# Performance work log

Hardware: AMD Instinct MI355X
Metric: run time of the kernel (lower is better)

The kernel has to match this reference:

```python
"""Hybrid diffusion / flow-matching backbone: DEPTH post-norm (DeepNorm) layers over latent tokens
with an un-noised context prefix sharing the same layer weights.

Each layer:
  1. Parallel head-group token mixer. One combined input projection; its columns are split into
     three head groups: multi-scale pooling (PoolFormer), chunked spatial gating (gMLP) and
     grouped-query attention with q/k RMS norm and 2-D axial rotary positions. The group outputs
     are concatenated and passed through one output projection.
  2. Expert-choice routed SwiGLU mixture of experts.
Every sub-layer is adaLN modulated (shift, scale, gate) from SiLU(c) for latent tokens and from
SiLU(c_ctx) for context tokens, and uses the residual update x <- LayerNorm(alpha * x + gate * f(h)).
Context tokens only read context tokens. Latent queries attend, in one softmax, to all latent keys
and all context keys.

Inputs:  x (BATCH, SEQ, D_MODEL), c (BATCH, D_MODEL), ctx (BATCH, CTX_LEN, D_MODEL), c_ctx (D_MODEL,)
         plus per-layer weights stacked on a leading DEPTH axis.
Output:  latent stream (BATCH, SEQ, D_MODEL).
"""
import jax, jax.numpy as jnp
from jax import lax

D_MODEL = 1024
BATCH = 8
SEQ = 4096
DEPTH = 4

CTX_LEN = 256
GRID_W = 64

POOL_WIDTH = D_MODEL // 4
POOL_WINDOWS = (2, 4, 8, 16)
POOL_GROUP = POOL_WIDTH // len(POOL_WINDOWS)
SGU_WIDTH = D_MODEL // 4
SGU_HEADS = 4
SGU_HEAD_DIM = SGU_WIDTH // SGU_HEADS
SGU_CHUNK = 128
ATTN_WIDTH = D_MODEL - POOL_WIDTH - SGU_WIDTH
HEAD_DIM = 64
N_HEADS = ATTN_WIDTH // HEAD_DIM
N_KV_HEADS = 2
KV_GROUP = N_HEADS // N_KV_HEADS
KV_WIDTH = N_KV_HEADS * HEAD_DIM
Q_BLOCK = 128
ROPE_THETA = 10000.0
ROPE_AXIS_FREQS = HEAD_DIM // 4
MIX_WIDTH = POOL_WIDTH + SGU_WIDTH + ATTN_WIDTH

OFF_POOL = 0
OFF_U = OFF_POOL + POOL_WIDTH
OFF_V = OFF_U + SGU_WIDTH
OFF_Q = OFF_V + SGU_WIDTH
OFF_K = OFF_Q + ATTN_WIDTH
OFF_VAL = OFF_K + KV_WIDTH
IN_WIDTH = OFF_VAL + KV_WIDTH

N_EXPERTS = 16
EXPERT_FF = D_MODEL
EC_CAPACITY_FACTOR = 2

DN_ALPHA = (2 * DEPTH) ** 0.25
DN_BETA = (8 * DEPTH) ** -0.25
LN_EPS = 1e-6


def layer_norm(x, g=None, b=None):
    xf = x.astype(jnp.float32)
    mu = jnp.mean(xf, axis=-1, keepdims=True)
    var = jnp.mean(jnp.square(xf - mu), axis=-1, keepdims=True)
    y = (xf - mu) * lax.rsqrt(var + LN_EPS)
    if g is not None:
        y = y * g.astype(jnp.float32) + b.astype(jnp.float32)
    return y.astype(x.dtype)


def rms_norm(x, g):
    xf = x.astype(jnp.float32)
    y = xf * lax.rsqrt(jnp.mean(jnp.square(xf), axis=-1, keepdims=True) + LN_EPS)
    return (y * g.astype(jnp.float32)).astype(x.dtype)


def modulation(cond, w_mod, b_mod):
    m = jax.nn.silu(cond) @ w_mod + b_mod
    return jnp.split(m[:, None, :], 6, axis=-1)


def modulate(x, shift, scale):
    return layer_norm(x) * (1 + scale) + shift


def axial_rope(n):
    rows = n // GRID_W
    r = jnp.repeat(jnp.arange(rows, dtype=jnp.float32), GRID_W)
    col = jnp.tile(jnp.arange(GRID_W, dtype=jnp.float32), rows)
    inv = ROPE_THETA ** (-jnp.arange(ROPE_AXIS_FREQS, dtype=jnp.float32) / ROPE_AXIS_FREQS)
    ang = jnp.concatenate([r[:, None] * inv, col[:, None] * inv], axis=-1)
    return jnp.cos(ang), jnp.sin(ang)


def apply_rope(x, cos, sin):
    half = HEAD_DIM // 2
    xf = x.astype(jnp.float32)
    x1, x2 = xf[..., :half], xf[..., half:]
    cs, sn = cos[None, :, None, :], sin[None, :, None, :]
    return jnp.concatenate([x1 * cs - x2 * sn, x2 * cs + x1 * sn], axis=-1).astype(x.dtype)


def heads(z, off, n):
    return z[..., off:off + n * HEAD_DIM].reshape(z.shape[0], z.shape[1], n, HEAD_DIM)


def multiscale_pool(p, w, scale):
    L = p.shape[1]
    t = jnp.arange(L)
    outs = []
    for g, win in enumerate(POOL_WINDOWS):
        pg = p[..., g * POOL_GROUP:(g + 1) * POOL_GROUP].astype(jnp.float32)
        cs = jnp.concatenate([jnp.zeros_like(pg[:, :1]), jnp.cumsum(pg, axis=1)], axis=1)
        lo = jnp.clip(t - win // 2, 0, L)
        hi = jnp.clip(t + win // 2, 0, L)
        mean = (cs[:, hi] - cs[:, lo]) / (hi - lo).astype(jnp.float32)[None, :, None]
        outs.append((mean - pg).astype(p.dtype) @ w[g])
    return jnp.concatenate(outs, axis=-1) * scale


def spatial_gating(u, v, g, w_s, b_s):
    B, L, _ = u.shape
    shp = (B, L // SGU_CHUNK, SGU_CHUNK, SGU_HEADS, SGU_HEAD_DIM)
    uh = jax.nn.gelu(u).reshape(shp)
    vh = layer_norm(jax.nn.gelu(v).reshape(shp)) * g
    mixed = jnp.einsum('hpq,bcqhd->bcphd', w_s, vh) + b_s.T[:, :, None]
    return (uh * mixed).reshape(B, L, SGU_WIDTH)


def block_attention(q, k, v):
    B, Lq = q.shape[0], q.shape[1]
    nb = Lq // Q_BLOCK
    qb = q.reshape(B, nb, Q_BLOCK, N_KV_HEADS, KV_GROUP, HEAD_DIM).transpose(1, 0, 2, 3, 4, 5)
    scale = HEAD_DIM ** -0.5

    def one_block(qi):
        s = jnp.einsum('bqkgd,bskd->bkgqs', qi, k).astype(jnp.float32) * scale
        p = jax.nn.softmax(s, axis=-1).astype(v.dtype)
        return jnp.einsum('bkgqs,bskd->bqkgd', p, v)

    o = lax.map(one_block, qb)
    return o.transpose(1, 0, 2, 3, 4, 5).reshape(B, Lq, N_HEADS * HEAD_DIM)


def mixer_output(z, attn, pool_w, pool_scale, sgu_g, sgu_w, sgu_b, w_out):
    pool = multiscale_pool(z[..., OFF_POOL:OFF_U], pool_w, pool_scale)
    sgu = spatial_gating(z[..., OFF_U:OFF_V], z[..., OFF_V:OFF_Q], sgu_g, sgu_w, sgu_b)
    return jnp.concatenate([pool, sgu, attn], axis=-1) @ w_out


def expert_choice_moe(h, w_router, w1, w3, w2):
    B, L, D = h.shape
    cap = EC_CAPACITY_FACTOR * L // N_EXPERTS
    aff = jax.nn.softmax((h @ w_router).astype(jnp.float32), axis=-1)
    gate, idx = lax.top_k(jnp.swapaxes(aff, 1, 2), cap)
    xg = jax.vmap(lambda hb, ib: hb[ib])(h, idx)
    hid = jax.nn.silu(jnp.einsum('becd,edf->becf', xg, w1)) * jnp.einsum('becd,edf->becf', xg, w3)
    y = jnp.einsum('becf,efd->becd', hid, w2) * gate[..., None].astype(h.dtype)
    return jax.vmap(lambda ib, yb: jnp.zeros((L, D), yb.dtype).at[ib.reshape(-1)].add(yb.reshape(-1, D)))(idx, y)


def setup_inputs(seed: int = 0) -> dict:
    key = jax.random.key(seed)
    ks = jax.random.split(key, 24)
    f32 = jnp.float32

    def nrm(k, shape, std):
        return jax.random.normal(k, shape, f32) * std

    w_in = nrm(ks[6], (DEPTH, D_MODEL, IN_WIDTH), D_MODEL ** -0.5)
    w_in = w_in.at[:, :, OFF_VAL:].multiply(DN_BETA)
    return {
        "x": nrm(ks[0], (BATCH, SEQ, D_MODEL), 1.0),
        "c": nrm(ks[1], (BATCH, D_MODEL), 1.0),
        "ctx": nrm(ks[2], (BATCH, CTX_LEN, D_MODEL), 1.0),
        "c_ctx": nrm(ks[3], (D_MODEL,), 1.0),
        "w_mod": nrm(ks[4], (DEPTH, D_MODEL, 6 * D_MODEL), 0.5 * D_MODEL ** -0.5),
        "b_mod": nrm(ks[5], (DEPTH, 6 * D_MODEL), 0.02),
        "w_in": w_in,
        "pool_w": nrm(ks[7], (DEPTH, len(POOL_WINDOWS), POOL_GROUP, POOL_GROUP), POOL_GROUP ** -0.5),
        "pool_scale": 1.0 + nrm(ks[8], (DEPTH, POOL_WIDTH), 0.02),
        "sgu_g": 1.0 + nrm(ks[9], (DEPTH, SGU_HEADS, SGU_HEAD_DIM), 0.02),
        "sgu_w": nrm(ks[10], (DEPTH, SGU_HEADS, SGU_CHUNK, SGU_CHUNK), 0.5 * SGU_CHUNK ** -0.5),
        "sgu_b": 1.0 + nrm(ks[11], (DEPTH, SGU_HEADS, SGU_CHUNK), 0.02),
        "q_g": 1.0 + nrm(ks[12], (DEPTH, HEAD_DIM), 0.02),
        "k_g": 1.0 + nrm(ks[13], (DEPTH, HEAD_DIM), 0.02),
        "w_out": nrm(ks[14], (DEPTH, MIX_WIDTH, D_MODEL), DN_BETA * MIX_WIDTH ** -0.5),
        "ln1_g": 1.0 + nrm(ks[15], (DEPTH, D_MODEL), 0.02),
        "ln1_b": nrm(ks[16], (DEPTH, D_MODEL), 0.02),
        "w_router": nrm(ks[17], (DEPTH, D_MODEL, N_EXPERTS), D_MODEL ** -0.5),
        "w1": nrm(ks[18], (DEPTH, N_EXPERTS, D_MODEL, EXPERT_FF), D_MODEL ** -0.5),
        "w3": nrm(ks[19], (DEPTH, N_EXPERTS, D_MODEL, EXPERT_FF), D_MODEL ** -0.5),
        "w2": nrm(ks[20], (DEPTH, N_EXPERTS, EXPERT_FF, D_MODEL), DN_BETA * EXPERT_FF ** -0.5),
        "ln2_g": 1.0 + nrm(ks[21], (DEPTH, D_MODEL), 0.02),
        "ln2_b": nrm(ks[22], (DEPTH, D_MODEL), 0.02),
    }


def reference(x, c, ctx, c_ctx, w_mod, b_mod, w_in, pool_w, pool_scale, sgu_g, sgu_w, sgu_b,
              q_g, k_g, w_out, ln1_g, ln1_b, w_router, w1, w3, w2, ln2_g, ln2_b):
    B, S, _ = x.shape
    cos, sin = axial_rope(S)
    xc = ctx
    for l in range(DEPTH):
        last = l == DEPTH - 1
        sh1, sc1, g1, sh2, sc2, g2 = modulation(c, w_mod[l], b_mod[l])
        csh1, csc1, cg1, csh2, csc2, cg2 = modulation(c_ctx[None, :], w_mod[l], b_mod[l])

        hl = modulate(x, sh1, sc1)
        hc = modulate(xc, csh1, csc1)
        zl = hl @ w_in[l]
        zc_kv = hc @ w_in[l][:, OFF_K:]
        kc = rms_norm(zc_kv[..., :KV_WIDTH].reshape(B, -1, N_KV_HEADS, HEAD_DIM), k_g[l])
        vc = zc_kv[..., KV_WIDTH:].reshape(B, -1, N_KV_HEADS, HEAD_DIM)

        ql = apply_rope(rms_norm(heads(zl, OFF_Q, N_HEADS), q_g[l]), cos, sin)
        kl = apply_rope(rms_norm(heads(zl, OFF_K, N_KV_HEADS), k_g[l]), cos, sin)
        vl = heads(zl, OFF_VAL, N_KV_HEADS)
        attn_l = block_attention(ql, jnp.concatenate([kl, kc], axis=1), jnp.concatenate([vl, vc], axis=1))
        yl = mixer_output(zl, attn_l, pool_w[l], pool_scale[l], sgu_g[l], sgu_w[l], sgu_b[l], w_out[l])

        if not last:
            zc = hc @ w_in[l][:, :OFF_K]
            qc = rms_norm(heads(zc, OFF_Q, N_HEADS), q_g[l])
            attn_c = block_attention(qc, kc, vc)
            yc = mixer_output(zc, attn_c, pool_w[l], pool_scale[l], sgu_g[l], sgu_w[l], sgu_b[l], w_out[l])
            xc = layer_norm(DN_ALPHA * xc + cg1 * yc, ln1_g[l], ln1_b[l])
            mc = expert_choice_moe(modulate(xc, csh2, csc2), w_router[l], w1[l], w3[l], w2[l])
            xc = layer_norm(DN_ALPHA * xc + cg2 * mc, ln2_g[l], ln2_b[l])

        x = layer_norm(DN_ALPHA * x + g1 * yl, ln1_g[l], ln1_b[l])
        ml = expert_choice_moe(modulate(x, sh2, sc2), w_router[l], w1[l], w3[l], w2[l])
        x = layer_norm(DN_ALPHA * x + g2 * ml, ln2_g[l], ln2_b[l])
    return x
```

## Files before the change

### kernel.hip

```cpp
#include <hip/hip_runtime.h>
#include <cstdio>
#include <cstdint>

#ifndef MK_PER_PHASE
#define MK_PER_PHASE 0
#endif

namespace pg8 {
#define PG8_LAS __attribute__((address_space(3)))
typedef unsigned short bf16_t;
typedef short bf16x8 __attribute__((ext_vector_type(8)));
typedef float f32x4 __attribute__((ext_vector_type(4)));
typedef unsigned u32x4 __attribute__((ext_vector_type(4)));
constexpr int BM = 256, BK = 64, HALF = 128, HTB = HALF * BK * 2  , STAGE_BYTES = 8 * HTB, NXCD = 8, WGM = 8;

__host__ __device__ __forceinline__ int lds_byte(int r, int c) { const int st = (r >> 4) * 2 + (c >> 5), rr = r & 15, cc = c & 31, ob = rr * 64 + cc * 2; return st * 1024 + (ob ^ (((ob >> 9) & 1) << 5)); }
__host__ __device__ __forceinline__ void stage_rc(int b, int& R, int& C) { const int st = b / 1024, sb = b % 1024, swz = sb ^ (((sb >> 9) & 1) << 5); R = (st >> 1) * 16 + swz / 64; C = (st & 1) * 32 + (swz % 64) / 2; }
__host__ __device__ __forceinline__ int perm32(int rho) { const int n = rho >> 4, i = rho & 15; return 8 * (i >> 2) + 4 * n + (i & 3); }

struct Unit { int pm, pn, e; };

__device__ __forceinline__ void xcd_remap(int& wgid, int nwg) { const int q = nwg / NXCD, r = nwg % NXCD, xcd = wgid % NXCD, off = wgid / NXCD; wgid = (xcd < r ? xcd * (q + 1) : r * (q + 1) + (xcd - r) * q) + off; }

struct DenseOrder {
// ... 479 lines not shown
    if (threadIdx.x == 0) (void)xb_add(&bar[XB_XCNT(b.x)], 1u);
    return b;
}
__device__ __forceinline__ void xcd_barrier_complete(unsigned* bar, unsigned x, unsigned& nloc, unsigned& nx) {
    const unsigned G = gridDim.x * gridDim.y * gridDim.z;
    unsigned sum, cnt, mine, sp = 0u;
    for (;;) {
        sum = 0u; cnt = 0u; mine = 0u;
#pragma unroll
        for (unsigned j = 0; j < 16; ++j) { const unsigned c = xb_ld(&bar[XB_XCNT(j)]); sum += c; cnt += (c > 0u) ? 1u : 0u; mine = (j == x) ? c : mine; }
        if (sum == G) break;
        __builtin_amdgcn_s_sleep(1);
        if ((++sp & 255u) == 0u) { if (xb_ld(&bar[XB_TMO])) break; if (sp > XB_SPIN_CAP) { atomicAdd(&bar[XB_TMO], 1u); break; } }
    }
    nloc = mine > 0u ? mine : 1u; nx = cnt > 0u ? cnt : 1u;
}
__device__ __forceinline__ void xcd_barrier(const XcdBarrier& b) {
    asm volatile("s_waitcnt vmcnt(0)" ::: "memory");
    __syncthreads();
    if (threadIdx.x == 0) {
        unsigned* bar = b.bar;
        __builtin_amdgcn_s_waitcnt(0);
        unsigned nloc = b.st[0], nx = b.st[1];
        if (nloc == 0u) { xcd_barrier_complete(bar, b.x, nloc, nx); b.st[0] = nloc; b.st[1] = nx; }
        const unsigned old = xb_add(&bar[XB_XSUB(b.x)], 1u);
        const unsigned gen = old / nloc;
        if (old + 1u == (gen + 1u) * nloc) {
            __builtin_amdgcn_fence(__ATOMIC_RELEASE, "agent");
            asm volatile("s_waitcnt vmcnt(0)" ::: "memory");
            const unsigned og = xb_add(&bar[XB_TOP], 1u);
            const unsigned tg = og / nx;
            if (og + 1u == (tg + 1u) * nx) xb_add(&bar[XB_TOPGEN], 1u);
            else XB_SPIN(xb_ld(&bar[XB_TOPGEN]) == tg, bar);
            __builtin_amdgcn_fence(__ATOMIC_ACQUIRE, "agent");
            xb_add(&bar[XB_XGEN(b.x)], 1u);
            asm volatile("s_waitcnt vmcnt(0)" ::: "memory");
        } else {
            XB_SPIN(xb_ld(&bar[XB_XGEN(b.x)]) == gen, bar);
            __builtin_amdgcn_fence(__ATOMIC_ACQUIRE, "agent");
            asm volatile("s_waitcnt vmcnt(0)" ::: "memory");
        }
    }
    __syncthreads();
}

struct Args { const float* in[23]; float* out; unsigned char* ws; int ph_lo, ph_hi; };
struct Frame {
    LAS unsigned char* lds;
    int tid, lane, wave, vcu, G;
    const float* const* in;
    float* out; unsigned char* ws;
};
__device__ __forceinline__ void frame_ids(Frame& F) { int t = threadIdx.x; asm volatile("" : "+v"(t)); F.tid = t; F.lane = t & 63; F.wave = __builtin_amdgcn_readfirstlane(t >> 6); }
__device__ __forceinline__ float wave_sum(float v) {
#pragma unroll
    for (int o = 1; o < 64; o <<= 1) v += __shfl_xor(v, o);
    return v;
}
__device__ __forceinline__ void row_ln(f32x4 (&v)[4]) {
    float s = 0.f;
#pragma unroll
    for (int j = 0; j < 4; ++j) s += (v[j].x + v[j].y) + (v[j].z + v[j].w);
    const float mean = wave_sum(s) * (1.f / D); float s2 = 0.f;
#pragma unroll
    for (int j = 0; j < 4; ++j) { v[j] = v[j] - mean; s2 += (v[j].x * v[j].x + v[j].y * v[j].y) + (v[j].z * v[j].z + v[j].w * v[j].w); }
    const float rstd = 1.f / sqrtf(wave_sum(s2) * (1.f / D) + LN_EPS);
#pragma unroll
    for (int j = 0; j < 4; ++j) v[j] = v[j] * rstd;
}
__device__ __forceinline__ void row_load(f32x4 (&v)[4], const float* p, int lane) {
    const GAS f32x4* r = (const GAS f32x4*)p + lane;
#pragma unroll
    for (int j = 0; j < 4; ++j) v[j] = r[64 * j];
}
__device__ __forceinline__ void row_store(const f32x4 (&v)[4], float* p, int lane) {
    GAS f32x4* r = (GAS f32x4*)p + lane;
#pragma unroll
    for (int j = 0; j < 4; ++j) r[64 * j] = v[j];
}
__device__ __forceinline__ void row_store_bf16(const f32x4 (&v)[4], bf16* p, int lane) {
    GAS v2u* o = (GAS v2u*)p + lane;
#pragma unroll
    for (int j = 0; j < 4; ++j) { v2u w; w.x = pk2(v[j].x, v[j].y); w.y = pk2(v[j].z, v[j].w); o[64 * j] = w; }
}
__device__ __forceinline__ void row_load_bf16(f32x4 (&v)[4], const bf16* p, int lane) {
    const GAS v2u* r = (const GAS v2u*)p + lane;
#pragma unroll
    for (int j = 0; j < 4; ++j) { const v2u w = r[64 * j]; v[j] = (f32x4){bflo(w.x), bfhi(w.x), bflo(w.y), bfhi(w.y)}; }
}
__device__ __forceinline__ int tok_cond(int tok) { return tok < TLAT ? (tok >> 12) : NBATCH; }
__device__ __forceinline__ const float* x_input_row(const Frame& F, int tok) { return tok < TLAT ? F.in[0] + (size_t)tok * D : F.in[2] + (size_t)(tok - TLAT) * D; }

__device__ const double ROPE_INV[16] = {1.0, 0.5623413251903491, 0.31622776601683794, 0.1778279410038923, 0.1, 0.05623413251903491, 0.03162277660168379, 0.01778279410038923,
    0.01, 0.005623413251903491, 0.0031622776601683794, 0.0017782794100389228, 0.001, 0.0005623413251903491, 0.00031622776601683794, 0.00017782794100389227};
__device__ __forceinline__ void sincos_small(double a, double& s, double& c) {
    const double k = rint(a * 0.15915494309189535);
    double r = fma(-k, 6.283185307179586, a); r = fma(-k, 2.4492935982947064e-16, r);
    const double x = r * 0.125, x2 = x * x;
    double sn = x * (1.0 + x2 * (-1.0 / 6 + x2 * (1.0 / 120 + x2 * (-1.0 / 5040 + x2 * (1.0 / 362880 + x2 * (-1.0 / 39916800))))));
    double cs = 1.0 + x2 * (-0.5 + x2 * (1.0 / 24 + x2 * (-1.0 / 720 + x2 * (1.0 / 40320 + x2 * (-1.0 / 3628800 + x2 * (1.0 / 479001600))))));
#pragma unroll
    for (int i = 0; i < 3; ++i) { const double s2 = 2.0 * sn * cs, c2 = 1.0 - 2.0 * sn * sn; sn = s2; cs = c2; }
    s = sn; c = cs;
}
__device__ __forceinline__ void p0_transpose_item(const float* W, int K, int N, bf16* WT, int kb, int nb, int drow0, LAS float* scr, int lane) {
    const int k0 = 64 * kb, n0 = 32 * nb;
#pragma unroll 8
    for (int i = 0; i < 32; ++i) { const int kk = 2 * i + (lane >> 5); scr[kk * 33 + (lane & 31)] = W[(size_t)(k0 + kk) * N + n0 + (lane & 31)]; }
    LDS_WAIT(); asm volatile("" ::: "memory");
    const int c = lane & 7;
// ... 146 lines not shown
              const int j0 = 16 * jb + 4 * fq; const f32x4 sc = *(const GAS f32x4*)(F.in[8] + (size_t)l * 256 + g * 64 + j0);
              v2u ow; ow.x = pk2(acc[0] * sc.x, acc[1] * sc.y); ow.y = pk2(acc[2] * sc.z, acc[3] * sc.w);
              *(GAS v2u*)(MIX + (size_t)(tok0 + p) * D + g * 64 + j0) = ow; } }
    }
    { bf16* Q = (bf16*)(F.ws + WS_Q); bf16* KB = (bf16*)(F.ws + WS_K); bf16* VB = (bf16*)(F.ws + WS_V);
      const float* COS = (const float*)(F.ws + WS_COS); const float* SIN = (const float*)(F.ws + WS_SIN);
      const int tt = (tid & 255) >> 3, sub = tid & 7; const int tok = tok0 + 32 * qt + tt; const int pos = pos0 + 32 * qt + tt;
      const size_t kvrow = (size_t)b * KVROWS + (isctx ? SEQ + pos : pos);
      f32x4 cs0 = (f32x4){1.f, 1.f, 1.f, 1.f}, cs1 = cs0, sn0 = (f32x4){0.f, 0.f, 0.f, 0.f}, sn1 = sn0;
      if (!isctx) { const GAS f32x4* cp = (const GAS f32x4*)(COS + (size_t)pos * 32 + 8 * (sub & 3)); const GAS f32x4* sp = (const GAS f32x4*)(SIN + (size_t)pos * 32 + 8 * (sub & 3));
          cs0 = cp[0]; cs1 = cp[1]; sn0 = sp[0]; sn1 = sp[1]; }
      const float cs[8] = {cs0.x, cs0.y, cs0.z, cs0.w, cs1.x, cs1.y, cs1.z, cs1.w}; const float sn[8] = {sn0.x, sn0.y, sn0.z, sn0.w, sn1.x, sn1.y, sn1.z, sn1.w};
#pragma unroll 1
      for (int ps = (kv_only ? 4 : 0); ps < 5; ++ps) {
          const int hs = 2 * ps + (tid >> 8);
          const bool isq = hs < 8;
          const int col = (isq ? OFF_Q + hs * 64 : OFF_K + (hs - 8) * 64) + 8 * sub;
          const v4u w = *(const GAS v4u*)(Z + (size_t)tok * INW + col);
          float x[8] = {bflo(w.x), bfhi(w.x), bflo(w.y), bfhi(w.y), bflo(w.z), bfhi(w.z), bflo(w.w), bfhi(w.w)};
          float ss = 0.f;
#pragma unroll
          for (int e = 0; e < 8; ++e) ss += x[e] * x[e];
          ss += __shfl_xor(ss, 1); ss += __shfl_xor(ss, 2); ss += __shfl_xor(ss, 4);
          const float r = 1.f / sqrtf(ss * (1.f / 64.f) + LN_EPS);
          const float* gp = (isq ? F.in[12] : F.in[13]) + (size_t)l * 64 + 8 * sub;
          float y[8], o[8];
#pragma unroll
          for (int e = 0; e < 8; ++e) y[e] = x[e] * r * gp[e];
#pragma unroll
          for (int e = 0; e < 8; ++e) { const float pr = __shfl_xor(y[e], 4); o[e] = (sub < 4) ? (y[e] * cs[e] - pr * sn[e]) : (y[e] * cs[e] + pr * sn[e]); }
          if (isq) {
#pragma unroll
              for (int e = 0; e < 8; ++e) o[e] *= 0.18033688011112042f;
          }
          v4u ow; ow.x = pk2(o[0], o[1]); ow.y = pk2(o[2], o[3]); ow.z = pk2(o[4], o[5]); ow.w = pk2(o[6], o[7]);
          if (isq) *(GAS v4u*)(Q + (size_t)tok * 512 + hs * 64 + 8 * sub) = ow;
          else *(GAS v4u*)(KB + kvrow * 128 + (hs - 8) * 64 + 8 * sub) = ow;
      }
      { const int t2 = tid >> 4, part = tid & 15; const int tk = tok0 + 32 * qt + t2; const int ps2 = pos0 + 32 * qt + t2;
        const size_t kr = (size_t)b * KVROWS + (isctx ? SEQ + ps2 : ps2);
        *(GAS v4u*)(VB + kr * 128 + 8 * part) = *(const GAS v4u*)(Z + (size_t)tk * INW + OFF_VAL + 8 * part); }
    }
    __syncthreads();
}

__device__ __forceinline__ void pf_rows(Frame& F, int l, bool last) {
    frame_ids(F);
    const float* MOD = (const float*)(F.ws + WS_MOD) + (size_t)l * NCOND * MODW;
    float* XB = (float*)(F.ws + WS_X); bf16* H = (bf16*)(F.ws + WS_H); const bf16* Y = (const bf16*)(F.ws + WS_Y); float* AFF = (float*)(F.ws + WS_AFF);
    LAS float* wrT = (LAS float*)(F.lds);
    { const float* wr = F.in[17] + (size_t)l * D * NEXP;
      for (int i = F.tid; i < D * NEXP; i += NWAVES * 64) { const int k = i >> 4, e = i & 15; wrT[e * D + k] = wr[i]; } }
    __syncthreads();
    const GAS f32x4* g1p = (const GAS f32x4*)(F.in[15] + (size_t)l * D) + F.lane; const GAS f32x4* b1p = (const GAS f32x4*)(F.in[16] + (size_t)l * D) + F.lane;
    const int gw = F.vcu * NWAVES + F.wave, NGW = F.G * NWAVES; const int ntok = last ? TLAT : TTOK;
    for (int tok = gw; tok < ntok; tok += NGW) {
        f32x4 v[4], y[4];
        row_load(v, l == 0 ? x_input_row(F, tok) : XB + (size_t)tok * D, F.lane);
        row_load_bf16(y, Y + (size_t)tok * D, F.lane);
        const float* md = MOD + (size_t)tok_cond(tok) * MODW;
        { const GAS f32x4* gp = (const GAS f32x4*)(md + 2 * D) + F.lane;
#pragma unroll
          for (int j = 0; j < 4; ++j) v[j] = v[j] * DN_ALPHA + gp[64 * j] * y[j]; }
        row_ln(v);
#pragma unroll
        for (int j = 0; j < 4; ++j) v[j] = v[j] * g1p[64 * j] + b1p[64 * j];
        row_store(v, XB + (size_t)tok * D, F.lane);
        row_ln(v);
        { const GAS f32x4* sh = (const GAS f32x4*)(md + 3 * D) + F.lane; const GAS f32x4* sc = (const GAS f32x4*)(md + 4 * D) + F.lane;
#pragma unroll
          for (int j = 0; j < 4; ++j) v[j] = v[j] * (sc[64 * j] + 1.0f) + sh[64 * j]; }
        row_store_bf16(v, H + (size_t)tok * D, F.lane);
        float lgm = -3.0e38f;
#pragma unroll 1
        for (int e = 0; e < NEXP; ++e) { float a = 0.f;
#pragma unroll
            for (int j = 0; j < 4; ++j) { const f32x4 w = *(const LAS f32x4*)(wrT + e * D + 256 * j + 4 * F.lane); a += (v[j].x * w.x + v[j].y * w.y) + (v[j].z * w.z + v[j].w * w.w); }
            a = wave_sum(a); lgm = (F.lane == e) ? a : lgm; }
        float mx = lgm;
#pragma unroll
        for (int o = 1; o < 16; o <<= 1) mx = fmaxf(mx, __shfl_xor(mx, o));
        const float ex = (F.lane < NEXP) ? expf(lgm - mx) : 0.f; float sum = ex;
#pragma unroll
        for (int o = 1; o < 16; o <<= 1) sum += __shfl_xor(sum, o);
        const float mine = ex / sum;
        if (F.lane < NEXP) AFF[(size_t)tok * NEXP + F.lane] = mine;
    }
    __syncthreads();
}

__device__ __forceinline__ void pg_item(Frame& F, int s, int e) {
    const float* AFF = (const float*)(F.ws + WS_AFF); int* ROWIDX = (int*)(F.ws + WS_ROWIDX); float* GATE = (float*)(F.ws + WS_GATE); int* INV = (int*)(F.ws + WS_INV);
    const bool isctx = s >= NBATCH; const int n = isctx ? CTXL : SEQ, cap = isctx ? CAP_C : CAP_L;
    const int tok0 = isctx ? TLAT + (s - NBATCH) * CTXL : s * SEQ;
    const int sbase = isctx ? NBATCH * CAP_L + (s - NBATCH) * CAP_C : s * CAP_L;
    LAS unsigned* hist = (LAS unsigned*)(F.lds);
    LAS unsigned* sel = (LAS unsigned*)(F.lds + 1024);
    LAS unsigned* wtot = (LAS unsigned*)(F.lds + 1088);
    const int tid = F.tid, lane = F.lane;
    unsigned bits[8];
#pragma unroll
    for (int i = 0; i < 8; ++i) { const int idx = 8 * tid + i; bits[i] = idx < n ? __builtin_bit_cast(unsigned, AFF[(size_t)(tok0 + idx) * NEXP + e]) : 0u; }
    unsigned prefix = 0u, krem = (unsigned)cap;
#pragma unroll 1
    for (int pass = 0; pass < 4; ++pass) {
        const int shift = 24 - 8 * pass;
        if (tid < 256) hist[tid] = 0u;
        __syncthreads();
#pragma unroll
        for (int i = 0; i < 8; ++i) { const bool valid = (8 * tid + i) < n; const bool match = (pass == 0) ? true : ((bits[i] >> (shift + 8)) == prefix);
            if (valid && match) __hip_atomic_fetch_add(&hist[(bits[i] >> shift) & 255u], 1u, __ATOMIC_RELAXED, __HIP_MEMORY_SCOPE_WORKGROUP); }
        __syncthreads();
        if (tid < 64) {
            unsigned c[4]; unsigned tot = 0u;
#pragma unroll
            for (int j = 0; j < 4; ++j) { c[j] = hist[255 - 4 * lane - j]; tot += c[j]; }
            unsigned incl = tot;
#pragma unroll
            for (int o = 1; o < 64; o <<= 1) { const unsigned t = __shfl_up(incl, o); if (lane >= o) incl += t; }
            unsigned run = incl - tot;
#pragma unroll
            for (int j = 0; j < 4; ++j) { if (run < krem && run + c[j] >= krem) { sel[0] = (unsigned)(255 - 4 * lane - j); sel[1] = krem - run; } run += c[j]; }
        }
        __syncthreads();
        prefix = (prefix << 8) | sel[0]; krem = sel[1];
        __syncthreads();
    }
    const unsigned thr = prefix;
    unsigned loc = 0u;
#pragma unroll
    for (int i = 0; i < 8; ++i) { const bool valid = (8 * tid + i) < n; loc += (valid && bits[i] > thr) ? 1u : 0u; loc += (valid && bits[i] == thr) ? 0x10000u : 0u; }
    unsigned incl = loc;
#pragma unroll
    for (int o = 1; o < 64; o <<= 1) { const unsigned t = __shfl_up(incl, o); if (lane >= o) incl += t; }
    if (lane == 63) wtot[F.wave] = incl;
    __syncthreads();
    unsigned before = incl - loc;
#pragma unroll
    for (int w = 0; w < NWAVES; ++w) before += (w < F.wave) ? wtot[w] : 0u;
#pragma unroll
    for (int i = 0; i < 8; ++i) { const int idx = 8 * tid + i;
        if (idx < n) { const unsigned g = before & 0xffffu, q = before >> 16; const bool gt = bits[i] > thr, eq = bits[i] == thr;
            int slot = -1;
            if (gt) slot = (int)(g + (q < krem ? q : krem)); else if (eq && q < krem) slot = (int)(g + q);
            const int tok = tok0 + idx;
            if (slot >= 0) { ROWIDX[(size_t)e * EROWS + sbase + slot] = tok; GATE[(size_t)e * EROWS + sbase + slot] = __builtin_bit_cast(float, bits[i]); }
            INV[(size_t)tok * NEXP + e] = slot >= 0 ? sbase + slot : -1;
            before += gt ? 1u : 0u; before += eq ? 0x10000u : 0u; } }
    __syncthreads();
}

__device__ __forceinline__ void pj_rows(Frame& F, int l, bool last) {
    frame_ids(F);
    const float* MOD = (const float*)(F.ws + WS_MOD) + (size_t)l * NCOND * MODW;
    float* XB = (float*)(F.ws + WS_X); bf16* H = (bf16*)(F.ws + WS_H); const bf16* YE = (const bf16*)(F.ws + WS_YEXP); const int* INV = (const int*)(F.ws + WS_INV);
    const GAS f32x4* g2p = (const GAS f32x4*)(F.in[21] + (size_t)l * D) + F.lane; const GAS f32x4* b2p = (const GAS f32x4*)(F.in[22] + (size_t)l * D) + F.lane;
    const int gw = F.vcu * NWAVES + F.wave, NGW = F.G * NWAVES; const int ntok = last ? TLAT : TTOK;
    for (int tok = gw; tok < ntok; tok += NGW) {
        const int invv = INV[(size_t)tok * NEXP + (F.lane & 15)];
        f32x4 ml[4];
#pragma unroll
        for (int j = 0; j < 4; ++j) ml[j] = (f32x4){0.f, 0.f, 0.f, 0.f};
#pragma unroll
        for (int e = 0; e < NEXP; ++e) { const int slot = __builtin_amdgcn_readlane(invv, e);
            if (slot >= 0) { f32x4 y[4]; row_load_bf16(y, YE + ((size_t)e * EROWS + slot) * D, F.lane);
#pragma unroll
                for (int j = 0; j < 4; ++j) ml[j] = ml[j] + y[j]; } }
        f32x4 v[4]; row_load(v, XB + (size_t)tok * D, F.lane);
        const float* md = MOD + (size_t)tok_cond(tok) * MODW;
        { const GAS f32x4* gp = (const GAS f32x4*)(md + 5 * D) + F.lane;
#pragma unroll
          for (int j = 0; j < 4; ++j) v[j] = v[j] * DN_ALPHA + gp[64 * j] * ml[j]; }
        row_ln(v);
#pragma unroll
        for (int j = 0; j < 4; ++j) v[j] = v[j] * g2p[64 * j] + b2p[64 * j];
        if (last) { row_store(v, F.out + (size_t)tok * D, F.lane); }
        else {
            row_store(v, XB + (size_t)tok * D, F.lane);
            row_ln(v);
            const float* mdn = md + (size_t)NCOND * MODW;
            const GAS f32x4* sh = (const GAS f32x4*)(mdn) + F.lane; const GAS f32x4* sc = (const GAS f32x4*)(mdn + D) + F.lane;
#pragma unroll
            for (int j = 0; j < 4; ++j) v[j] = v[j] * (sc[64 * j] + 1.0f) + sh[64 * j];
            row_store_bf16(v, H + (size_t)tok * D, F.lane);
        }
    }
}

constexpr int NPHASE = 2 + 9 * DEPTH;
__global__ void __launch_bounds__(NWAVES * 64, 2) fwd_kernel(Args args) {
    extern __shared__ __attribute__((aligned(16))) unsigned char lds[];
    Frame F;
    F.lds = (LAS unsigned char*)lds;
    F.tid = threadIdx.x; F.lane = F.tid & 63; F.wave = __builtin_amdgcn_readfirstlane(F.tid >> 6);
    F.G = gridDim.x; { const int bx = blockIdx.x; F.vcu = (F.G % 8 == 0) ? (bx % 8) * (F.G / 8) + bx / 8 : bx; }
    F.in = args.in; F.out = args.out; F.ws = args.ws;
    volatile LAS unsigned* MISC = (volatile LAS unsigned*)(F.lds + MISC_OFF);
    for (int u = F.tid; u < (LDS_BYTES - LDSCTL_OFF) / 4; u += NWAVES * 64) ((LAS unsigned*)(F.lds + LDSCTL_OFF))[u] = 0u;
    __syncthreads();
    XcdBarrier bar; bar.bar = (unsigned*)(args.ws + WS_CTL) + CW_BAR; bar.x = 0; bar.st = nullptr;
#if !MK_PER_PHASE
    bar = xcd_barrier_post((unsigned*)(args.ws + WS_CTL) + CW_BAR, MISC + 8);
#endif
    const int lo = args.ph_lo, hi = args.ph_hi;
#define IN(k) (lo <= (k) && (k) < hi)
#if MK_PER_PHASE
#define SEAM(k) do { } while (0)
#else
#define SEAM(k) do { if (IN((k) + 1)) xcd_barrier(bar); } while (0)
#endif
    if (IN(0)) { p0_prologue(F); SEAM(0); }
    if (IN(1)) { p1_mod_rows(F); SEAM(1); }
#pragma unroll 1
    for (int l = 0; l < DEPTH; ++l) {
        const int pb = 2 + 9 * l; const bool last = (l == DEPTH - 1);
        if (IN(pb + 0)) {
            pg8::DenseOrder S; S.A = (const bf16*)(F.ws + WS_H); S.Bt = (const bf16*)(F.ws + WS_WIN) + (size_t)l * INW * D; S.K = D; S.nN = INW / 256; S.G = F.G; S.c = (int)blockIdx.x;
            if (last) { S.nM = TLAT / 256; S.extra_pm0 = TLAT / 256; S.n_extra = TCTX / 256; S.extra_pn = 5; } else { S.nM = TTOK / 256; S.extra_pm0 = 0; S.n_extra = 0; S.extra_pn = 0; }
            S.nwg = S.nM * S.nN;
            pg8::EpiBf16Plain E{(bf16*)(F.ws + WS_Z), INW};
            pg8::gemm_phase<pg8::EpiBf16Plain, pg8::DenseOrder, true>(F.lds + RING_OFF, S, E);
            SEAM(pb + 0);
        }
        if (IN(pb + 1)) {
            frame_ids(F);
            const int nlat = (TLAT / 128) * 4, nall = (TTOK / 128) * 4;
            for (int it = F.vcu; it < nall; it += F.G) pc_item(F, l, it >> 2, it & 3, last && it >= nlat);
            SEAM(pb + 1);
        }
        if (IN(pb + 2)) {
            const attn_body::bf16* Q = (const attn_body::bf16*)(F.ws + WS_Q); const attn_body::bf16* KB = (const attn_body::bf16*)(F.ws + WS_K); const attn_body::bf16* VB = (const attn_body::bf16*)(F.ws + WS_V);
            attn_body::bf16* MIX = (attn_body::bf16*)(F.ws + WS_MIX);
            const int nun = last ? 1024 : 1024 + 64;
            for (int L = F.vcu; L < nun; L += F.G) {
                if (L < 1024) { const int i = L >> 8, v = L & 255, x = v >> 5, j = v & 31; const int b = x, kvh = i >> 1, h = kvh * 4 + (j & 3), qb = (i & 1) * 8 + (j >> 2);
                    attn_body::attn_unit<8>(Q + ((size_t)b * SEQ + qb * 256) * 512 + h * 64, KB + (size_t)b * KVROWS * 128 + kvh * 64, VB + (size_t)b * KVROWS * 128 + kvh * 64,
                                            MIX + ((size_t)b * SEQ + qb * 256) * D + 512 + h * 64, KVROWS / 64, (char*)lds + RING_OFF); }
                else { const int c = L - 1024, b = c >> 3, h = c & 7, kvh = h >> 2;
                    attn_body::attn_unit<8>(Q + ((size_t)TLAT + b * CTXL) * 512 + h * 64, KB + ((size_t)b * KVROWS + SEQ) * 128 + kvh * 64, VB + ((size_t)b * KVROWS + SEQ) * 128 + kvh * 64,
                                            MIX + ((size_t)TLAT + b * CTXL) * D + 512 + h * 64, CTXL / 64, (char*)lds + RING_OFF); }
            }
            SEAM(pb + 2);
        }
        if (IN(pb + 3)) {
            pg8::DenseOrder S; S.A = (const bf16*)(F.ws + WS_MIX); S.Bt = (const bf16*)(F.ws + WS_WOUT) + (size_t)l * D * D; S.K = D; S.nN = D / 256; S.G = F.G; S.c = (int)blockIdx.x;
            S.nM = (last ? TLAT : TTOK) / 256; S.extra_pm0 = 0; S.n_extra = 0; S.extra_pn = 0; S.nwg = S.nM * S.nN;
            pg8::EpiBf16Plain E{(bf16*)(F.ws + WS_Y), D};
            pg8::gemm_phase<pg8::EpiBf16Plain, pg8::DenseOrder, true>(F.lds + RING_OFF, S, E);
            SEAM(pb + 3);
        }
        if (IN(pb + 4)) { pf_rows(F, l, last); SEAM(pb + 4); }
        if (IN(pb + 5)) {
            frame_ids(F);
            const int nit = (last ? NBATCH : 2 * NBATCH) * NEXP;
            for (int it = F.vcu; it < nit; it += F.G) pg_item(F, it >> 4, it & 15);
            SEAM(pb + 5);
        }
        if (IN(pb + 6)) {
            pg8::MoeOrder<true> S; S.A = (const bf16*)(F.ws + WS_H); S.Bt = (const bf16*)(F.ws + WS_W13) + (size_t)l * NEXP * 2 * D * D; S.rowidx = (const int*)(F.ws + WS_ROWIDX);
            S.K = D; S.nRT = last ? 16 : 17; S.nPN = 8; S.ERP = EROWS; S.BRP = 2 * D; S.nwg = NEXP * S.nRT * S.nPN; S.G = F.G; S.c = (int)blockIdx.x;
            pg8::EpiSwiglu E{(bf16*)(F.ws + WS_HID), EROWS};
            pg8::gemm_phase<pg8::EpiSwiglu, pg8::MoeOrder<true>, true>(F.lds + RING_OFF, S, E);
            SEAM(pb + 6);
        }
        if (IN(pb + 7)) {
            pg8::MoeOrder<false> S; S.A = (const bf16*)(F.ws + WS_HID); S.Bt = (const bf16*)(F.ws + WS_W2) + (size_t)l * NEXP * D * D; S.rowidx = nullptr;
            S.K = D; S.nRT = last ? 16 : 17; S.nPN = 4; S.ERP = EROWS; S.BRP = D; S.nwg = NEXP * S.nRT * S.nPN; S.G = F.G; S.c = (int)blockIdx.x;
            pg8::EpiGate E{(bf16*)(F.ws + WS_YEXP), (const float*)(F.ws + WS_GATE), EROWS};
            pg8::gemm_phase<pg8::EpiGate, pg8::MoeOrder<false>, true>(F.lds + RING_OFF, S, E);
            SEAM(pb + 7);
        }
        if (IN(pb + 8)) { pj_rows(F, l, last); if (!last) SEAM(pb + 8); }
    }
#undef IN
#undef SEAM
}

extern "C" void kernel_launch(void* const* d_in, const int* in_sizes, int n_in, void* d_out, int out_size, void* d_ws, size_t ws_size, hipStream_t stream) {
    static int grid = 0;
    if (grid == 0) {
        if (n_in != 23 || in_sizes[0] != TLAT * D || out_size != TLAT * D || ws_size < WS_END) { fprintf(stderr, "kernel_launch: unexpected shapes / workspace (n_in %d, ws %zu); nothing launched\n", n_in, ws_size); grid = -1; return; }
        int dev = 0, cus = 0, per_cu = 0;
        if (hipGetDevice(&dev) != hipSuccess || hipDeviceGetAttribute(&cus, hipDeviceAttributeMultiprocessorCount, dev) != hipSuccess) { grid = -1; return; }
        if (hipFuncSetAttribute((const void*)fwd_kernel, hipFuncAttributeMaxDynamicSharedMemorySize, LDS_BYTES) != hipSuccess) { fprintf(stderr, "kernel_launch: hipFuncSetAttribute failed\n"); grid = -1; return; }
        if (hipOccupancyMaxActiveBlocksPerMultiprocessor(&per_cu, (const void*)fwd_kernel, NWAVES * 64, LDS_BYTES) != hipSuccess || per_cu < 1) { fprintf(stderr, "kernel_launch: occupancy query says %d\n", per_cu); }
        (void)hipGetLastError();
        grid = cus;
    }
    if (grid < 0) return;
    if (hipMemsetAsync((char*)d_ws + WS_CTL, 0, CTL_ZERO_BYTES, stream) != hipSuccess) return;
    Args a{};
    for (int i = 0; i < 23; ++i) a.in[i] = (const float*)d_in[i];
    a.out = (float*)d_out; a.ws = (unsigned char*)d_ws;
#if MK_PER_PHASE
    for (int p = 0; p < NPHASE; ++p) { a.ph_lo = p; a.ph_hi = p + 1; hipLaunchKernelGGL(fwd_kernel, dim3(grid), dim3(NWAVES * 64), LDS_BYTES, stream, a); }
#else
    a.ph_lo = 0; a.ph_hi = NPHASE; hipLaunchKernelGGL(fwd_kernel, dim3(grid), dim3(NWAVES * 64), LDS_BYTES, stream, a);
#endif
}
```

Measured before the change: 6.109 ms.

## Give row phases contiguous token ranges with prefetch, DPP reductions, and sparse expert gather

The per-token post-norm row phases (pf_rows, pj_rows) now give each wave a contiguous block of tokens instead of a strided set. The next row's x and y loads are software-prefetched, and LayerNorm gamma/beta and the adaLN modulation vectors are hoisted so they reload only when the condition index changes. Wave reductions use DPP row moves plus permlane swaps instead of shfl_xor. The expert combine visits only experts that selected the token, via a ballot mask, and loads two expert rows at a time. REPEAT macros for profiling are also added but default to 1; the cost is more register pressure from the prefetch buffers.

```diff
diff --git a/kernel.hip b/kernel.hip
--- a/kernel.hip
+++ b/kernel.hip
@@ -555,10 +555,14 @@
     float* out; unsigned char* ws;
 };
 __device__ __forceinline__ void frame_ids(Frame& F) { int t = threadIdx.x; asm volatile("" : "+v"(t)); F.tid = t; F.lane = t & 63; F.wave = __builtin_amdgcn_readfirstlane(t >> 6); }
+template <int CTRL> __device__ __forceinline__ float dppmov(float v) { return __uint_as_float((unsigned)__builtin_amdgcn_update_dpp(0, (int)__float_as_uint(v), CTRL, 0xf, 0xf, true)); }
+__device__ __forceinline__ float xsum16(float v) { auto r = __builtin_amdgcn_permlane16_swap(__float_as_uint(v), __float_as_uint(v), false, false); return __uint_as_float(r[0]) + __uint_as_float(r[1]); }
+__device__ __forceinline__ float xsum32(float v) { auto r = __builtin_amdgcn_permlane32_swap(__float_as_uint(v), __float_as_uint(v), false, false); return __uint_as_float(r[0]) + __uint_as_float(r[1]); }
+__device__ __forceinline__ float xmax16(float v) { auto r = __builtin_amdgcn_permlane16_swap(__float_as_uint(v), __float_as_uint(v), false, false); return fmaxf(__uint_as_float(r[0]), __uint_as_float(r[1])); }
+__device__ __forceinline__ float xmax32(float v) { auto r = __builtin_amdgcn_permlane32_swap(__float_as_uint(v), __float_as_uint(v), false, false); return fmaxf(__uint_as_float(r[0]), __uint_as_float(r[1])); }
 __device__ __forceinline__ float wave_sum(float v) {
-#pragma unroll
-    for (int o = 1; o < 64; o <<= 1) v += __shfl_xor(v, o);
-    return v;
+    v += dppmov<0xB1>(v); v += dppmov<0x4E>(v); v += dppmov<0x141>(v); v += dppmov<0x140>(v);
+    return xsum32(xsum16(v));
 }
 __device__ __forceinline__ void row_ln(f32x4 (&v)[4]) {
     float s = 0.f;
@@ -811,39 +815,57 @@
     { const float* wr = F.in[17] + (size_t)l * D * NEXP;
       for (int i = F.tid; i < D * NEXP; i += NWAVES * 64) { const int k = i >> 4, e = i & 15; wrT[e * D + k] = wr[i]; } }
     __syncthreads();
-    const GAS f32x4* g1p = (const GAS f32x4*)(F.in[15] + (size_t)l * D) + F.lane; const GAS f32x4* b1p = (const GAS f32x4*)(F.in[16] + (size_t)l * D) + F.lane;
     const int gw = F.vcu * NWAVES + F.wave, NGW = F.G * NWAVES; const int ntok = last ? TLAT : TTOK;
-    for (int tok = gw; tok < ntok; tok += NGW) {
-        f32x4 v[4], y[4];
-        row_load(v, l == 0 ? x_input_row(F, tok) : XB + (size_t)tok * D, F.lane);
-        row_load_bf16(y, Y + (size_t)tok * D, F.lane);
-        const float* md = MOD + (size_t)tok_cond(tok) * MODW;
-        { const GAS f32x4* gp = (const GAS f32x4*)(md + 2 * D) + F.lane;
-#pragma unroll
-          for (int j = 0; j < 4; ++j) v[j] = v[j] * DN_ALPHA + gp[64 * j] * y[j]; }
-        row_ln(v);
-#pragma unroll
-        for (int j = 0; j < 4; ++j) v[j] = v[j] * g1p[64 * j] + b1p[64 * j];
-        row_store(v, XB + (size_t)tok * D, F.lane);
-        row_ln(v);
-        { const GAS f32x4* sh = (const GAS f32x4*)(md + 3 * D) + F.lane; const GAS f32x4* sc = (const GAS f32x4*)(md + 4 * D) + F.lane;
-#pragma unroll
-          for (int j = 0; j < 4; ++j) v[j] = v[j] * (sc[64 * j] + 1.0f) + sh[64 * j]; }
-        row_store_bf16(v, H + (size_t)tok * D, F.lane);
-        float lgm = -3.0e38f;
+    const int R = (ntok + NGW - 1) / NGW; const int r0 = gw * R; const int r1 = (r0 + R < ntok) ? r0 + R : ntok;
+    if (r0 < r1) {
+        f32x4 lg[4], lb[4];
+        { const GAS f32x4* g1p = (const GAS f32x4*)(F.in[15] + (size_t)l * D) + F.lane; const GAS f32x4* b1p = (const GAS f32x4*)(F.in[16] + (size_t)l * D) + F.lane;
+#pragma unroll
+          for (int j = 0; j < 4; ++j) { lg[j] = g1p[64 * j]; lb[j] = b1p[64 * j]; } }
+        f32x4 xv[4]; v2u yv[4];
+        { const GAS f32x4* xr = (const GAS f32x4*)(l == 0 ? x_input_row(F, r0) : XB + (size_t)r0 * D) + F.lane; const GAS v2u* yr = (const GAS v2u*)(Y + (size_t)r0 * D) + F.lane;
+#pragma unroll
+          for (int j = 0; j < 4; ++j) { xv[j] = xr[64 * j]; yv[j] = yr[64 * j]; } }
+        int cond = -1; f32x4 g1[4], sh2[4], sc2[4];
+#pragma unroll
+        for (int j = 0; j < 4; ++j) { g1[j] = (f32x4){0.f, 0.f, 0.f, 0.f}; sh2[j] = g1[j]; sc2[j] = g1[j]; }
 #pragma unroll 1
-        for (int e = 0; e < NEXP; ++e) { float a = 0.f;
-#pragma unroll
-            for (int j = 0; j < 4; ++j) { const f32x4 w = *(const LAS f32x4*)(wrT + e * D + 256 * j + 4 * F.lane); a += (v[j].x * w.x + v[j].y * w.y) + (v[j].z * w.z + v[j].w * w.w); }
-            a = wave_sum(a); lgm = (F.lane == e) ? a : lgm; }
-        float mx = lgm;
-#pragma unroll
-        for (int o = 1; o < 16; o <<= 1) mx = fmaxf(mx, __shfl_xor(mx, o));
-        const float ex = (F.lane < NEXP) ? expf(lgm - mx) : 0.f; float sum = ex;
-#pragma unroll
-        for (int o = 1; o < 16; o <<= 1) sum += __shfl_xor(sum, o);
-        const float mine = ex / sum;
-        if (F.lane < NEXP) AFF[(size_t)tok * NEXP + F.lane] = mine;
+        for (int tok = r0; tok < r1; ++tok) {
+            const int tn = (tok + 1 < r1) ? tok + 1 : tok;
+            f32x4 nx[4]; v2u ny[4];
+            { const GAS f32x4* xr = (const GAS f32x4*)(l == 0 ? x_input_row(F, tn) : XB + (size_t)tn * D) + F.lane; const GAS v2u* yr = (const GAS v2u*)(Y + (size_t)tn * D) + F.lane;
+#pragma unroll
+              for (int j = 0; j < 4; ++j) { nx[j] = xr[64 * j]; ny[j] = yr[64 * j]; } }
+            const int c = tok_cond(tok);
+            if (c != cond) { cond = c; const float* md = MOD + (size_t)c * MODW;
+                const GAS f32x4* gp = (const GAS f32x4*)(md + 2 * D) + F.lane; const GAS f32x4* sh = (const GAS f32x4*)(md + 3 * D) + F.lane; const GAS f32x4* sc = (const GAS f32x4*)(md + 4 * D) + F.lane;
+#pragma unroll
+                for (int j = 0; j < 4; ++j) { g1[j] = gp[64 * j]; sh2[j] = sh[64 * j]; sc2[j] = sc[64 * j] + 1.0f; } }
+            f32x4 v[4];
+#pragma unroll
+            for (int j = 0; j < 4; ++j) { const f32x4 y = (f32x4){bflo(yv[j].x), bfhi(yv[j].x), bflo(yv[j].y), bfhi(yv[j].y)}; v[j] = xv[j] * DN_ALPHA + g1[j] * y; }
+            row_ln(v);
+#pragma unroll
+            for (int j = 0; j < 4; ++j) v[j] = v[j] * lg[j] + lb[j];
+            row_store(v, XB + (size_t)tok * D, F.lane);
+            row_ln(v);
+#pragma unroll
+            for (int j = 0; j < 4; ++j) v[j] = v[j] * sc2[j] + sh2[j];
+            row_store_bf16(v, H + (size_t)tok * D, F.lane);
+            float lgm = -3.0e38f;
+#pragma unroll 1
+            for (int e = 0; e < NEXP; ++e) { float a = 0.f;
+#pragma unroll
+                for (int j = 0; j < 4; ++j) { const f32x4 w = *(const LAS f32x4*)(wrT + e * D + 256 * j + 4 * F.lane); a += (v[j].x * w.x + v[j].y * w.y) + (v[j].z * w.z + v[j].w * w.w); }
+                a = wave_sum(a); lgm = (F.lane == e) ? a : lgm; }
+            float mx = lgm;
+            mx = fmaxf(mx, dppmov<0xB1>(mx)); mx = fmaxf(mx, dppmov<0x4E>(mx)); mx = fmaxf(mx, dppmov<0x141>(mx)); mx = fmaxf(mx, dppmov<0x140>(mx));
+            const float ex = (F.lane < NEXP) ? expf(lgm - mx) : 0.f; float sum = ex;
+            sum += dppmov<0xB1>(sum); sum += dppmov<0x4E>(sum); sum += dppmov<0x141>(sum); sum += dppmov<0x140>(sum);
+            if (F.lane < NEXP) AFF[(size_t)tok * NEXP + F.lane] = ex / sum;
+#pragma unroll
+            for (int j = 0; j < 4; ++j) { xv[j] = nx[j]; yv[j] = ny[j]; }
+        }
     }
     __syncthreads();
 }
@@ -913,40 +935,83 @@
     frame_ids(F);
     const float* MOD = (const float*)(F.ws + WS_MOD) + (size_t)l * NCOND * MODW;
     float* XB = (float*)(F.ws + WS_X); bf16* H = (bf16*)(F.ws + WS_H); const bf16* YE = (const bf16*)(F.ws + WS_YEXP); const int* INV = (const int*)(F.ws + WS_INV);
-    const GAS f32x4* g2p = (const GAS f32x4*)(F.in[21] + (size_t)l * D) + F.lane; const GAS f32x4* b2p = (const GAS f32x4*)(F.in[22] + (size_t)l * D) + F.lane;
     const int gw = F.vcu * NWAVES + F.wave, NGW = F.G * NWAVES; const int ntok = last ? TLAT : TTOK;
-    for (int tok = gw; tok < ntok; tok += NGW) {
-        const int invv = INV[(size_t)tok * NEXP + (F.lane & 15)];
-        f32x4 ml[4];
-#pragma unroll
-        for (int j = 0; j < 4; ++j) ml[j] = (f32x4){0.f, 0.f, 0.f, 0.f};
-#pragma unroll
-        for (int e = 0; e < NEXP; ++e) { const int slot = __builtin_amdgcn_readlane(invv, e);
-            if (slot >= 0) { f32x4 y[4]; row_load_bf16(y, YE + ((size_t)e * EROWS + slot) * D, F.lane);
-#pragma unroll
-                for (int j = 0; j < 4; ++j) ml[j] = ml[j] + y[j]; } }
-        f32x4 v[4]; row_load(v, XB + (size_t)tok * D, F.lane);
-        const float* md = MOD + (size_t)tok_cond(tok) * MODW;
-        { const GAS f32x4* gp = (const GAS f32x4*)(md + 5 * D) + F.lane;
-#pragma unroll
-          for (int j = 0; j < 4; ++j) v[j] = v[j] * DN_ALPHA + gp[64 * j] * ml[j]; }
-        row_ln(v);
-#pragma unroll
-        for (int j = 0; j < 4; ++j) v[j] = v[j] * g2p[64 * j] + b2p[64 * j];
-        if (last) { row_store(v, F.out + (size_t)tok * D, F.lane); }
-        else {
-            row_store(v, XB + (size_t)tok * D, F.lane);
+    const int R = (ntok + NGW - 1) / NGW; const int r0 = gw * R; const int r1 = (r0 + R < ntok) ? r0 + R : ntok;
+    if (r0 < r1) {
+        f32x4 lg[4], lb[4];
+        { const GAS f32x4* g2p = (const GAS f32x4*)(F.in[21] + (size_t)l * D) + F.lane; const GAS f32x4* b2p = (const GAS f32x4*)(F.in[22] + (size_t)l * D) + F.lane;
+#pragma unroll
+          for (int j = 0; j < 4; ++j) { lg[j] = g2p[64 * j]; lb[j] = b2p[64 * j]; } }
+        f32x4 xv[4]; int invv = INV[(size_t)r0 * NEXP + (F.lane & 15)];
+        row_load(xv, XB + (size_t)r0 * D, F.lane);
+        int cond = -1; f32x4 g2[4], sh1[4], sc1[4];
+#pragma unroll
+        for (int j = 0; j < 4; ++j) { g2[j] = (f32x4){0.f, 0.f, 0.f, 0.f}; sh1[j] = g2[j]; sc1[j] = g2[j]; }
+#pragma unroll 1
+        for (int tok = r0; tok < r1; ++tok) {
+            const int tn = (tok + 1 < r1) ? tok + 1 : tok;
+            f32x4 nx[4]; row_load(nx, XB + (size_t)tn * D, F.lane); const int ninv = INV[(size_t)tn * NEXP + (F.lane & 15)];
+            const int c = tok_cond(tok);
+            if (c != cond) { cond = c; const float* md = MOD + (size_t)c * MODW; const float* mdn = md + (size_t)NCOND * MODW;
+                const GAS f32x4* gp = (const GAS f32x4*)(md + 5 * D) + F.lane;
+#pragma unroll
+                for (int j = 0; j < 4; ++j) g2[j] = gp[64 * j];
+                if (!last) { const GAS f32x4* sh = (const GAS f32x4*)(mdn) + F.lane; const GAS f32x4* sc = (const GAS f32x4*)(mdn + D) + F.lane;
+#pragma unroll
+                    for (int j = 0; j < 4; ++j) { sh1[j] = sh[64 * j]; sc1[j] = sc[64 * j] + 1.0f; } } }
+            f32x4 ml[4];
+#pragma unroll
+            for (int j = 0; j < 4; ++j) ml[j] = (f32x4){0.f, 0.f, 0.f, 0.f};
+            unsigned mask = (unsigned)__builtin_amdgcn_ballot_w64(F.lane < NEXP && invv >= 0);
+            while (mask) {
+                const int e0 = __builtin_ctz(mask); mask &= mask - 1u; const bool two = mask != 0u; const int e1 = two ? __builtin_ctz(mask) : e0; if (two) mask &= mask - 1u;
+                const int s0 = __builtin_amdgcn_readlane(invv, e0), s1 = __builtin_amdgcn_readlane(invv, e1);
+                const GAS v2u* p0 = (const GAS v2u*)(YE + ((size_t)e0 * EROWS + s0) * D) + F.lane; const GAS v2u* p1 = (const GAS v2u*)(YE + ((size_t)e1 * EROWS + s1) * D) + F.lane;
+                v2u a[4], b[4];
+#pragma unroll
+                for (int j = 0; j < 4; ++j) { a[j] = p0[64 * j]; b[j] = p1[64 * j]; }
+#pragma unroll
+                for (int j = 0; j < 4; ++j) { ml[j] = ml[j] + (f32x4){bflo(a[j].x), bfhi(a[j].x), bflo(a[j].y), bfhi(a[j].y)};
+                    if (two) ml[j] = ml[j] + (f32x4){bflo(b[j].x), bfhi(b[j].x), bflo(b[j].y), bfhi(b[j].y)}; }
+            }
+            f32x4 v[4];
+#pragma unroll
+            for (int j = 0; j < 4; ++j) v[j] = xv[j] * DN_ALPHA + g2[j] * ml[j];
             row_ln(v);
-            const float* mdn = md + (size_t)NCOND * MODW;
-            const GAS f32x4* sh = (const GAS f32x4*)(mdn) + F.lane; const GAS f32x4* sc = (const GAS f32x4*)(mdn + D) + F.lane;
-#pragma unroll
-            for (int j = 0; j < 4; ++j) v[j] = v[j] * (sc[64 * j] + 1.0f) + sh[64 * j];
-            row_store_bf16(v, H + (size_t)tok * D, F.lane);
+#pragma unroll
+            for (int j = 0; j < 4; ++j) v[j] = v[j] * lg[j] + lb[j];
+            if (last) { row_store(v, F.out + (size_t)tok * D, F.lane); }
+            else {
+                row_store(v, XB + (size_t)tok * D, F.lane);
+                row_ln(v);
+#pragma unroll
+                for (int j = 0; j < 4; ++j) v[j] = v[j] * sc1[j] + sh1[j];
+                row_store_bf16(v, H + (size_t)tok * D, F.lane);
+            }
+#pragma unroll
+            for (int j = 0; j < 4; ++j) xv[j] = nx[j];
+            invv = ninv;
         }
     }
 }
 
 constexpr int NPHASE = 2 + 9 * DEPTH;
+#ifndef REP_P0
+#define REP_P0 1
+#endif
+#ifndef REP_GEMM
+#define REP_GEMM 1
+#endif
+#ifndef REP_PD
+#define REP_PD 1
+#endif
+#ifndef REP_PC
+#define REP_PC 1
+#endif
+#ifndef REP_PG
+#define REP_PG 1
+#endif
+#define REPEAT(n) _Pragma("unroll") for (int rep_ = 0; rep_ < (n); ++rep_)
 __global__ void __launch_bounds__(NWAVES * 64, 2) fwd_kernel(Args args) {
     extern __shared__ __attribute__((aligned(16))) unsigned char lds[];
     Frame F;
@@ -968,7 +1033,7 @@
 #else
 #define SEAM(k) do { if (IN((k) + 1)) xcd_barrier(bar); } while (0)
 #endif
-    if (IN(0)) { p0_prologue(F); SEAM(0); }
+    if (IN(0)) { REPEAT(REP_P0) { p0_prologue(F); __syncthreads(); } SEAM(0); }
     if (IN(1)) { p1_mod_rows(F); SEAM(1); }
 #pragma unroll 1
     for (int l = 0; l < DEPTH; ++l) {
@@ -978,20 +1043,20 @@
             if (last) { S.nM = TLAT / 256; S.extra_pm0 = TLAT / 256; S.n_extra = TCTX / 256; S.extra_pn = 5; } else { S.nM = TTOK / 256; S.extra_pm0 = 0; S.n_extra = 0; S.extra_pn = 0; }
             S.nwg = S.nM * S.nN;
             pg8::EpiBf16Plain E{(bf16*)(F.ws + WS_Z), INW};
-            pg8::gemm_phase<pg8::EpiBf16Plain, pg8::DenseOrder, true>(F.lds + RING_OFF, S, E);
+            REPEAT(REP_GEMM) { pg8::gemm_phase<pg8::EpiBf16Plain, pg8::DenseOrder, true>(F.lds + RING_OFF, S, E); }
             SEAM(pb + 0);
         }
         if (IN(pb + 1)) {
             frame_ids(F);
             const int nlat = (TLAT / 128) * 4, nall = (TTOK / 128) * 4;
-            for (int it = F.vcu; it < nall; it += F.G) pc_item(F, l, it >> 2, it & 3, last && it >= nlat);
+            REPEAT(REP_PC) { for (int it = F.vcu; it < nall; it += F.G) pc_item(F, l, it >> 2, it & 3, last && it >= nlat); }
             SEAM(pb + 1);
         }
         if (IN(pb + 2)) {
             const attn_body::bf16* Q = (const attn_body::bf16*)(F.ws + WS_Q); const attn_body::bf16* KB = (const attn_body::bf16*)(F.ws + WS_K); const attn_body::bf16* VB = (const attn_body::bf16*)(F.ws + WS_V);
             attn_body::bf16* MIX = (attn_body::bf16*)(F.ws + WS_MIX);
             const int nun = last ? 1024 : 1024 + 64;
-            for (int L = F.vcu; L < nun; L += F.G) {
+            REPEAT(REP_PD) for (int L = F.vcu; L < nun; L += F.G) {
                 if (L < 1024) { const int i = L >> 8, v = L & 255, x = v >> 5, j = v & 31; const int b = x, kvh = i >> 1, h = kvh * 4 + (j & 3), qb = (i & 1) * 8 + (j >> 2);
                     attn_body::attn_unit<8>(Q + ((size_t)b * SEQ + qb * 256) * 512 + h * 64, KB + (size_t)b * KVROWS * 128 + kvh * 64, VB + (size_t)b * KVROWS * 128 + kvh * 64,
                                             MIX + ((size_t)b * SEQ + qb * 256) * D + 512 + h * 64, KVROWS / 64, (char*)lds + RING_OFF); }
@@ -1005,28 +1070,28 @@
             pg8::DenseOrder S; S.A = (const bf16*)(F.ws + WS_MIX); S.Bt = (const bf16*)(F.ws + WS_WOUT) + (size_t)l * D * D; S.K = D; S.nN = D / 256; S.G = F.G; S.c = (int)blockIdx.x;
             S.nM = (last ? TLAT : TTOK) / 256; S.extra_pm0 = 0; S.n_extra = 0; S.extra_pn = 0; S.nwg = S.nM * S.nN;
             pg8::EpiBf16Plain E{(bf16*)(F.ws + WS_Y), D};
-            pg8::gemm_phase<pg8::EpiBf16Plain, pg8::DenseOrder, true>(F.lds + RING_OFF, S, E);
+            REPEAT(REP_GEMM) { pg8::gemm_phase<pg8::EpiBf16Plain, pg8::DenseOrder, true>(F.lds + RING_OFF, S, E); }
             SEAM(pb + 3);
         }
         if (IN(pb + 4)) { pf_rows(F, l, last); SEAM(pb + 4); }
         if (IN(pb + 5)) {
             frame_ids(F);
             const int nit = (last ? NBATCH : 2 * NBATCH) * NEXP;
-            for (int it = F.vcu; it < nit; it += F.G) pg_item(F, it >> 4, it & 15);
+            REPEAT(REP_PG) { for (int it = F.vcu; it < nit; it += F.G) pg_item(F, it >> 4, it & 15); }
             SEAM(pb + 5);
         }
         if (IN(pb + 6)) {
             pg8::MoeOrder<true> S; S.A = (const bf16*)(F.ws + WS_H); S.Bt = (const bf16*)(F.ws + WS_W13) + (size_t)l * NEXP * 2 * D * D; S.rowidx = (const int*)(F.ws + WS_ROWIDX);
             S.K = D; S.nRT = last ? 16 : 17; S.nPN = 8; S.ERP = EROWS; S.BRP = 2 * D; S.nwg = NEXP * S.nRT * S.nPN; S.G = F.G; S.c = (int)blockIdx.x;
             pg8::EpiSwiglu E{(bf16*)(F.ws + WS_HID), EROWS};
-            pg8::gemm_phase<pg8::EpiSwiglu, pg8::MoeOrder<true>, true>(F.lds + RING_OFF, S, E);
+            REPEAT(REP_GEMM) { pg8::gemm_phase<pg8::EpiSwiglu, pg8::MoeOrder<true>, true>(F.lds + RING_OFF, S, E); }
             SEAM(pb + 6);
         }
         if (IN(pb + 7)) {
             pg8::MoeOrder<false> S; S.A = (const bf16*)(F.ws + WS_HID); S.Bt = (const bf16*)(F.ws + WS_W2) + (size_t)l * NEXP * D * D; S.rowidx = nullptr;
             S.K = D; S.nRT = last ? 16 : 17; S.nPN = 4; S.ERP = EROWS; S.BRP = D; S.nwg = NEXP * S.nRT * S.nPN; S.G = F.G; S.c = (int)blockIdx.x;
             pg8::EpiGate E{(bf16*)(F.ws + WS_YEXP), (const float*)(F.ws + WS_GATE), EROWS};
-            pg8::gemm_phase<pg8::EpiGate, pg8::MoeOrder<false>, true>(F.lds + RING_OFF, S, E);
+            REPEAT(REP_GEMM) { pg8::gemm_phase<pg8::EpiGate, pg8::MoeOrder<false>, true>(F.lds + RING_OFF, S, E); }
             SEAM(pb + 7);
         }
         if (IN(pb + 8)) { pj_rows(F, l, last); if (!last) SEAM(pb + 8); }
```

Result: faster. 5.509 ms (-9.8%).
